# Kernel tuning notes

Measured on AMD Instinct MI355X. Metric: run time of the kernel, lower is better.

The kernel has to match this reference:

```python
"""Hybrid parallel-head-group backbone layer for a latent diffusion / flow-matching generator.

Inputs:
  x      (BATCH, SEQ, D_MODEL)     noisy latent tokens, flattened grid (row = t // GRID_W, col = t % GRID_W)
  c      (BATCH, D_MODEL)          per-sample conditioning vector (timestep + pooled condition)
  ctx    (BATCH, CTX_LEN, D_MODEL) context token sequence (un-noised prefix of the same trunk)
  c_ctx  (D_MODEL,)                learned constant modulation vector for context tokens
  per-layer weights stacked over DEPTH.
Output:
  (BATCH, SEQ, D_MODEL) updated latent stream.

Each layer: adaLN-modulated pre-RMSNorm -> one combined input projection whose columns are split
into two head groups: (A) 2-D neighbourhood attention (8x16 clamped window, learned 2-D relative
position bias, axial rotary on latent-latent scores, QK-norm, plus all context keys in the same
softmax) and (B) gated short convolution B * conv3(C * u). Each branch is multiplied by its own
SiLU gate path, outputs are concatenated and mapped by one output projection, then added to the
residual with the adaLN gate.
"""
import jax, jax.numpy as jnp
from jax import lax

D_MODEL = 1024
BATCH = 8
SEQ = 2048
DEPTH = 1

GRID_W = 64
CTX_LEN = 256
D_MIX = D_MODEL
D_ATTN = D_MIX // 2
D_CONV = D_MIX - D_ATTN
HEAD_DIM = 64
N_HEADS = D_ATTN // HEAD_DIM
WIN_H = 8
WIN_W = 16
CONV_K = 3
ROPE_THETA = 10000.0
RMS_EPS = 1e-6
SPLIT_POINTS = (D_ATTN, 2 * D_ATTN, 3 * D_ATTN, 4 * D_ATTN,
                4 * D_ATTN + D_CONV, 4 * D_ATTN + 2 * D_CONV, 4 * D_ATTN + 3 * D_CONV)
D_IN = 4 * D_ATTN + 4 * D_CONV


def rmsnorm(x, g):
    xf = x.astype(jnp.float32)
    y = xf * lax.rsqrt(jnp.mean(xf * xf, axis=-1, keepdims=True) + RMS_EPS)
    return (y * g.astype(jnp.float32)).astype(x.dtype)


def adaln(cond, w_ada, b_ada):
    m = jax.nn.silu(cond) @ w_ada + b_ada
    return jnp.split(m, 3, axis=-1)


def heads(t):
    return t.reshape(*t.shape[:-1], N_HEADS, HEAD_DIM)


def axial_rope(t, n_cols):
    S = t.shape[1]
    nf = HEAD_DIM // 4
    inv = ROPE_THETA ** (-jnp.arange(nf, dtype=jnp.float32) / nf)
    pos = jnp.arange(S, dtype=jnp.int32)
    row = (pos // n_cols).astype(jnp.float32)
    col = (pos % n_cols).astype(jnp.float32)
    ang = jnp.stack([row[:, None] * inv, col[:, None] * inv], axis=1)
    cos = jnp.cos(ang)[:, None, :, None, :]
    sin = jnp.sin(ang)[:, None, :, None, :]
    tf = t.astype(jnp.float32).reshape(*t.shape[:-1], 2, 2, nf)
    rot = jnp.stack([-tf[..., 1, :], tf[..., 0, :]], axis=-2)
    return (tf * cos + rot * sin).reshape(t.shape).astype(t.dtype)


def neighbourhood_attention(q, k, v, kc, vc, rpb):
    Bn, S, H, Dh = q.shape
    rows = S // GRID_W
    wh = min(WIN_H, rows)
    scale = Dh ** -0.5
    q_plain = q.reshape(Bn, rows, GRID_W, H, Dh)
    q_rot = axial_rope(q, GRID_W).reshape(Bn, rows, GRID_W, H, Dh)
    k_rot = axial_rope(k, GRID_W).reshape(Bn, rows, GRID_W, H, Dh)
    v_g = v.reshape(Bn, rows, GRID_W, H, Dh)
    qi = jnp.arange(rows)
    row_start = jnp.clip(qi - wh // 2, 0, rows - wh)
    row_idx = row_start[:, None] + jnp.arange(wh)[None, :]
    k_rows = k_rot[:, row_idx]
    v_rows = v_g[:, row_idx]
    cols = jnp.arange(GRID_W)
    col_start = jnp.clip(cols - WIN_W // 2, 0, GRID_W - WIN_W)
    col_valid = (cols[None, :] >= col_start[:, None]) & (cols[None, :] < col_start[:, None] + WIN_W)
    dr = row_idx - qi[:, None] + (WIN_H - 1)
    dc = jnp.clip(cols[None, :] - cols[:, None] + (WIN_W - 1), 0, 2 * WIN_W - 2)
    bias = rpb[:, dr[:, None, :, None], dc[None, :, None, :]].astype(jnp.float32)
    s_lat = jnp.einsum('biqhd,birkhd->bhiqrk', q_rot, k_rows,
                       preferred_element_type=jnp.float32) * scale + bias
    s_lat = jnp.where(col_valid[:, None, :], s_lat, -jnp.inf)
    s_ctx = jnp.einsum('biqhd,blhd->bhiql', q_plain, kc,
                       preferred_element_type=jnp.float32) * scale
    n_lat = wh * GRID_W
    s = jnp.concatenate([s_lat.reshape(*s_lat.shape[:4], n_lat), s_ctx], axis=-1)
    p = jax.nn.softmax(s, axis=-1).astype(v.dtype)
    p_lat = p[..., :n_lat].reshape(s_lat.shape)
    p_ctx = p[..., n_lat:]
    o = (jnp.einsum('bhiqrk,birkhd->biqhd', p_lat, v_rows)
         + jnp.einsum('bhiql,blhd->biqhd', p_ctx, vc))
    return o.reshape(Bn, S, H * Dh)


def context_attention(qc, kc, vc):
    Bn, L, H, Dh = qc.shape
    s = jnp.einsum('blhd,bmhd->bhlm', qc, kc, preferred_element_type=jnp.float32) * (Dh ** -0.5)
    p = jax.nn.softmax(s, axis=-1).astype(vc.dtype)
    return jnp.einsum('bhlm,bmhd->blhd', p, vc).reshape(Bn, L, H * Dh)


def centred_short_conv(u, w, b):
    L = u.shape[1]
    pad = CONV_K // 2
    up = jnp.pad(u, ((0, 0), (pad, pad), (0, 0)))
    y = b
    for i in range(CONV_K):
        y = y + up[:, i:i + L] * w[i]
    return y


def gated_short_conv(u, bg, cg, zc, conv_w, conv_b):
    return bg * centred_short_conv(cg * u, conv_w, conv_b) * jax.nn.silu(zc)


def hybrid_layer(x, ctx, c, c_ctx, w_ada, b_ada, norm_g, w_in, q_norm_g, k_norm_g,
                 rpb, conv_w, conv_b, w_out, update_ctx):
    shift, scale, gate = adaln(c, w_ada, b_ada)
    shift_c, scale_c, gate_c = adaln(c_ctx, w_ada, b_ada)
    h = rmsnorm(x, norm_g) * (1 + scale[:, None]) + shift[:, None]
    hc = rmsnorm(ctx, norm_g) * (1 + scale_c) + shift_c
    q, k, v, za, u, bg, cg, zc = jnp.split(h @ w_in, SPLIT_POINTS, axis=-1)
    q = rmsnorm(heads(q), q_norm_g)
    k = rmsnorm(heads(k), k_norm_g)
    if update_ctx:
        qc, kc, vc, zac, uc, bgc, cgc, zcc = jnp.split(hc @ w_in, SPLIT_POINTS, axis=-1)
    else:
        kc, vc = jnp.split(hc @ w_in[:, D_ATTN:3 * D_ATTN], 2, axis=-1)
    kc = rmsnorm(heads(kc), k_norm_g)
    vc = heads(vc)
    attn = neighbourhood_attention(q, k, heads(v), kc, vc, rpb) * jax.nn.silu(za)
    conv = gated_short_conv(u, bg, cg, zc, conv_w, conv_b)
    x_new = x + gate[:, None] * (jnp.concatenate([attn, conv], axis=-1) @ w_out)
    if update_ctx:
        qc = rmsnorm(heads(qc), q_norm_g)
        attn_c = context_attention(qc, kc, vc) * jax.nn.silu(zac)
        conv_c = gated_short_conv(uc, bgc, cgc, zcc, conv_w, conv_b)
        ctx_new = ctx + gate_c * (jnp.concatenate([attn_c, conv_c], axis=-1) @ w_out)
    else:
        ctx_new = ctx
    return x_new, ctx_new


def setup_inputs(seed: int = 0) -> dict:
    key = jax.random.key(seed)
    ks = jax.random.split(key, 14)
    f32 = jnp.float32
    x = jax.random.normal(ks[0], (BATCH, SEQ, D_MODEL), f32)
    c = jax.random.normal(ks[1], (BATCH, D_MODEL), f32)
    ctx = jax.random.normal(ks[2], (BATCH, CTX_LEN, D_MODEL), f32)
    c_ctx = jax.random.normal(ks[3], (D_MODEL,), f32)
    w_ada = jax.random.normal(ks[4], (DEPTH, D_MODEL, 3 * D_MODEL), f32) * (0.5 * D_MODEL ** -0.5)
    b_ada = jax.random.normal(ks[5], (DEPTH, 3 * D_MODEL), f32) * 0.01
    norm_g = 1.0 + 0.1 * jax.random.normal(ks[6], (DEPTH, D_MODEL), f32)
    w_in = jax.random.normal(ks[7], (DEPTH, D_MODEL, D_IN), f32) * D_MODEL ** -0.5
    q_norm_g = 1.0 + 0.1 * jax.random.normal(ks[8], (DEPTH, HEAD_DIM), f32)
    k_norm_g = 1.0 + 0.1 * jax.random.normal(ks[9], (DEPTH, HEAD_DIM), f32)
    rpb = 0.1 * jax.random.normal(ks[10], (DEPTH, N_HEADS, 2 * WIN_H - 1, 2 * WIN_W - 1), f32)
    conv_w = jax.random.normal(ks[11], (DEPTH, CONV_K, D_CONV), f32) * CONV_K ** -0.5
    conv_b = 0.01 * jax.random.normal(ks[12], (DEPTH, D_CONV), f32)
    w_out = jax.random.normal(ks[13], (DEPTH, D_MIX, D_MODEL), f32) * D_MIX ** -0.5
    return {"x": x, "c": c, "ctx": ctx, "c_ctx": c_ctx, "w_ada": w_ada, "b_ada": b_ada,
            "norm_g": norm_g, "w_in": w_in, "q_norm_g": q_norm_g, "k_norm_g": k_norm_g,
            "rpb": rpb, "conv_w": conv_w, "conv_b": conv_b, "w_out": w_out}


def reference(x, c, ctx, c_ctx, w_ada, b_ada, norm_g, w_in, q_norm_g, k_norm_g,
              rpb, conv_w, conv_b, w_out):
    for l in range(DEPTH):
        x, ctx = hybrid_layer(x, ctx, c, c_ctx, w_ada[l], b_ada[l], norm_g[l], w_in[l],
                              q_norm_g[l], k_norm_g[l], rpb[l], conv_w[l], conv_b[l], w_out[l],
                              update_ctx=(l < DEPTH - 1))
    return x
```

## Files before the change

kernel.hip:

```cpp
#include <hip/hip_runtime.h>
#include <hip/hip_cooperative_groups.h>
#include <cstdio>
#include <cstdint>
namespace cg = cooperative_groups;

#ifndef N_LAUNCH_MODE
#define N_LAUNCH_MODE 1
#endif

#ifndef PROBE_REP
#define PROBE_REP -1
#endif

#define LAS __attribute__((address_space(3)))
typedef unsigned short bf16_t;
typedef short bf16x8 __attribute__((ext_vector_type(8)));
typedef float f32x4 __attribute__((ext_vector_type(4)));
typedef float f32x2 __attribute__((ext_vector_type(2)));
typedef unsigned u32x4 __attribute__((ext_vector_type(4)));
typedef unsigned u32x2 __attribute__((ext_vector_type(2)));
typedef __bf16 bf16x2_t __attribute__((ext_vector_type(2)));

constexpr int NBATCH = 8, SEQ = 2048, DM = 1024, CTXL = 256, NH = 8, HD = 64;
constexpr int MLAT = NBATCH * SEQ, MCTX = NBATCH * CTXL, MTOT = MLAT + MCTX;
constexpr int DIN = 4096, NADA = 3072;
constexpr float RMS_EPS = 1e-6f;
constexpr float LOG2E = 1.4426950408889634f;

constexpr size_t MiB = 1u << 20;
constexpr size_t WS_WT = 0;
constexpr size_t WS_WO = 8 * MiB;
constexpr size_t WS_ADAP = 10 * MiB;
constexpr size_t WS_GATE = 11 * MiB;
constexpr size_t WS_ROPE = 11 * MiB + 65536;
constexpr size_t WS_BND = 11 * MiB + 131072;
constexpr size_t WS_BAR = 11 * MiB + 262144;
constexpr size_t BAR_BYTES = 16384;
constexpr int LDS_MISC = 147456 - 64;
constexpr size_t WS_XN = 12 * MiB;
constexpr size_t WS_QP = 48 * MiB;
constexpr size_t WS_QR = 64 * MiB;
constexpr size_t WS_KR = 80 * MiB;
constexpr size_t WS_KC = 96 * MiB;
constexpr size_t WS_VT = 98 * MiB;
constexpr size_t WS_ZA = 116 * MiB;
constexpr size_t WS_CG = 132 * MiB;
constexpr size_t WS_MIX = 164 * MiB;
constexpr size_t WS_END = 196 * MiB;

constexpr int LDS_BYTES = 147456;
constexpr int NTHREADS = 512;

struct Params {
    const float *x, *c, *ctx, *c_ctx, *w_ada, *b_ada, *norm_g, *w_in, *q_norm_g, *k_norm_g, *rpb, *conv_w, *conv_b, *w_out;
    float* out; unsigned char* ws; int ph_lo, ph_hi;
};

__device__ __forceinline__ unsigned cvtpk(float lo, float hi) { f32x2 v = {lo, hi}; bf16x2_t b = __builtin_convertvector(v, bf16x2_t); return __builtin_bit_cast(unsigned, b); }
__device__ __forceinline__ float bf2f(unsigned short h) { return __builtin_bit_cast(float, (unsigned)h << 16); }
__device__ __forceinline__ float silu_f(float v) { return v * __builtin_amdgcn_rcpf(1.0f + __builtin_amdgcn_exp2f(-v * LOG2E)); }
__device__ __forceinline__ float wave_sum(float v) {
#pragma unroll
    for (int o = 1; o < 64; o <<= 1) v += __shfl_xor(v, o);
    return v;
}

constexpr int BM = 256, BK = 64, HALF = 128, HTB = HALF * BK * 2, KDIM = 1024;
constexpr size_t TSTEP = (size_t)BM * KDIM * 2;
__device__ __forceinline__ int lds_byte(int r, int c) { const int st = (r >> 4) * 2 + (c >> 5), rr = r & 15, cc = c & 31, ob = rr * 64 + cc * 2; return st * 1024 + (ob ^ (((ob >> 9) & 1) << 5)); }
__device__ __forceinline__ void stage_rc(int b, int& R, int& C) { const int st = b / 1024, sb = b % 1024, swz = sb ^ (((sb >> 9) & 1) << 5); R = (st >> 1) * 16 + swz / 64; C = (st & 1) * 32 + (swz % 64) / 2; }
__device__ __forceinline__ int perm32(int rho) { const int n = rho >> 4, i = rho & 15; return 8 * (i >> 2) + 4 * n + (i & 3); }

struct Unit { const char* a; const char* b; int kind, pm, pn; };

struct EpiCtx {
    bf16_t *QP, *QR, *KR, *KC, *VT, *ZA, *CG;
    const float *gq, *gk, *rope;
    const float *x, *gate; float* out;
};

template <int PH>
__device__ __forceinline__ void epilogue(const f32x4 (&acc)[2][2][4][2], const Unit& u, int wr, int wc, int fr, int fq, const EpiCtx& E) {
    if constexpr (PH == 4) {
        const int b = (u.pm * BM) >> 11;
        const int c0 = u.pn * BM + wc * 32 + fq * 8;
        f32x4 gv[2][2];
#pragma unroll
        for (int bj = 0; bj < 2; ++bj)
#pragma unroll
            for (int n = 0; n < 2; ++n) gv[bj][n] = *(const f32x4*)(E.gate + b * DM + c0 + bj * HALF + 4 * n);
#pragma unroll
        for (int ai = 0; ai < 2; ++ai)
#pragma unroll
            for (int m = 0; m < 4; ++m) {
                const size_t off = (size_t)(u.pm * BM + ai * HALF + wr * 64 + m * 16 + fr) * DM + c0;
#pragma unroll
                for (int bj = 0; bj < 2; ++bj)
#pragma unroll
                    for (int n = 0; n < 2; ++n) {
                        const f32x4 xv = *(const f32x4*)(E.x + off + bj * HALF + 4 * n);
                        *(f32x4*)(E.out + off + bj * HALF + 4 * n) = xv + gv[bj][n] * acc[ai][bj][m][n];
                    }
            }
    } else {
        const int kind = u.kind;
        if (kind == 0 || kind == 1 || kind == 5) {
            const bool isq = (kind == 0);
            const float* g = isq ? E.gq : E.gk;
            const float qs = isq ? 0.125f * LOG2E : 1.0f;
            const int head = 4 * (u.pn & 1) + wc;
            f32x4 gv[2][2];
#pragma unroll
            for (int bj = 0; bj < 2; ++bj)
#pragma unroll
                for (int n = 0; n < 2; ++n) gv[bj][n] = *(const f32x4*)(g + 32 * bj + 16 * n + 4 * fq);
#pragma unroll
            for (int ai = 0; ai < 2; ++ai)
#pragma unroll
                for (int m = 0; m < 4; ++m) {
                    const int r = u.pm * BM + ai * HALF + wr * 64 + m * 16 + fr;
                    f32x4 v[2][2]; float ss = 0.f;
#pragma unroll
                    for (int bj = 0; bj < 2; ++bj)
#pragma unroll
                        for (int n = 0; n < 2; ++n) { v[bj][n] = acc[ai][bj][m][n]; const f32x4 t = v[bj][n] * v[bj][n]; ss += (t[0] + t[1]) + (t[2] + t[3]); }
                    ss += __shfl_xor(ss, 16); ss += __shfl_xor(ss, 32);
                    const float rinv = __builtin_amdgcn_rsqf(ss * (1.0f / 64.0f) + RMS_EPS) * qs;
#pragma unroll
                    for (int bj = 0; bj < 2; ++bj)
#pragma unroll
                        for (int n = 0; n < 2; ++n) v[bj][n] = v[bj][n] * rinv * gv[bj][n];
                    if (kind == 5) {
                        const int rc = r - MLAT, b = rc >> 8, l = rc & 255;
                        bf16_t* dst = E.KC + ((size_t)((b * NH + head) * CTXL + l)) * HD + fq * 16;
#pragma unroll
                        for (int bj = 0; bj < 2; ++bj) { u32x4 w; w.x = cvtpk(v[bj][0][0], v[bj][0][1]); w.y = cvtpk(v[bj][0][2], v[bj][0][3]); w.z = cvtpk(v[bj][1][0], v[bj][1][1]); w.w = cvtpk(v[bj][1][2], v[bj][1][3]); *(u32x4*)(dst + bj * 8) = w; }
                    } else {
                        const int b = r >> 11, t = r & 2047, grow = t >> 6, gcol = t & 63;
                        const size_t rowoff = ((size_t)((b * NH + head) * SEQ + t)) * HD + fq * 16;
                        if (isq) {
                            bf16_t* dst = E.QP + rowoff;
#pragma unroll
                            for (int bj = 0; bj < 2; ++bj) { u32x4 w; w.x = cvtpk(v[bj][0][0], v[bj][0][1]); w.y = cvtpk(v[bj][0][2], v[bj][0][3]); w.z = cvtpk(v[bj][1][0], v[bj][1][1]); w.w = cvtpk(v[bj][1][2], v[bj][1][3]); *(u32x4*)(dst + bj * 8) = w; }
                        }
                        bf16_t* dst = (isq ? E.QR : E.KR) + rowoff;
#pragma unroll
                        for (int bj = 0; bj < 2; ++bj) {
                            const int pos = bj ? gcol : grow;
                            const f32x4 cs = *(const f32x4*)(E.rope + pos * 16 + 4 * fq), sn = *(const f32x4*)(E.rope + 1024 + pos * 16 + 4 * fq);
                            const f32x4 o0 = v[bj][0] * cs - v[bj][1] * sn, o1 = v[bj][1] * cs + v[bj][0] * sn;
                            u32x4 w; w.x = cvtpk(o0[0], o0[1]); w.y = cvtpk(o0[2], o0[3]); w.z = cvtpk(o1[0], o1[1]); w.w = cvtpk(o1[2], o1[3]);
                            *(u32x4*)(dst + bj * 8) = w;
                        }
                    }
                }
        } else if (kind == 2) {
            const int c0 = (u.pn - 6) * BM + wc * 32 + fq * 8;
#pragma unroll
            for (int ai = 0; ai < 2; ++ai)
#pragma unroll
                for (int m = 0; m < 4; ++m) {
                    bf16_t* dst = E.ZA + (size_t)(u.pm * BM + ai * HALF + wr * 64 + m * 16 + fr) * 512 + c0;
#pragma unroll
                    for (int bj = 0; bj < 2; ++bj) {
                        const f32x4 a0 = acc[ai][bj][m][0], a1 = acc[ai][bj][m][1];
                        u32x4 w; w.x = cvtpk(silu_f(a0[0]), silu_f(a0[1])); w.y = cvtpk(silu_f(a0[2]), silu_f(a0[3])); w.z = cvtpk(silu_f(a1[0]), silu_f(a1[1])); w.w = cvtpk(silu_f(a1[2]), silu_f(a1[3]));
                        *(u32x4*)(dst + bj * HALF) = w;
                    }
                }
        } else if (kind == 3) {
            const int ch0 = (u.pn - 8) * 64 + wc * 16 + fq * 4;
#pragma unroll
            for (int ai = 0; ai < 2; ++ai)
#pragma unroll
                for (int m = 0; m < 4; ++m) {
                    const f32x4 uu = acc[ai][0][m][0], bg = acc[ai][0][m][1], cgv = acc[ai][1][m][0], zc = acc[ai][1][m][1];
                    const f32x4 cu = cgv * uu;
                    f32x4 gz;
#pragma unroll
                    for (int j = 0; j < 4; ++j) gz[j] = bg[j] * silu_f(zc[j]);
                    u32x4 w; w.x = cvtpk(cu[0], cu[1]); w.y = cvtpk(cu[2], cu[3]); w.z = cvtpk(gz[0], gz[1]); w.w = cvtpk(gz[2], gz[3]);
                    *(u32x4*)(E.CG + (size_t)(u.pm * BM + ai * HALF + wr * 64 + m * 16 + fr) * 1024 + ch0 * 2) = w;
                }
        } else {
            const int c0 = u.pn * BM + wc * 32 + fq * 8;
// ... 60 lines not shown
#define PG8_WAIT_V(n) asm volatile("s_waitcnt vmcnt(" #n ")" ::: "memory")
#define PG8_WAIT_L(n) asm volatile("s_waitcnt lgkmcnt(" #n ")" ::: "memory")
#define PG8_BAR __builtin_amdgcn_s_barrier()
#define PG8_SCHED __builtin_amdgcn_sched_barrier(0)
    Unit cur, nxt; int ui = 0;
    if (!S.next(0, cur)) return;
    f32x4 acc[2][2][4][2];
#pragma unroll
    for (int a = 0; a < 2; ++a)
#pragma unroll
        for (int b = 0; b < 2; ++b)
#pragma unroll
            for (int m = 0; m < 4; ++m)
#pragma unroll
                for (int n = 0; n < 2; ++n) acc[a][b][m][n] = (f32x4){0.f, 0.f, 0.f, 0.f};
    bf16x8 At[4][2], B0[2][2], B1[2][2];
    const char* cA = cur.a; const char* cB = cur.b;
    PG8_STAGE(PG8_SB(0, 0), cB, voffB); PG8_STAGE(PG8_SB(0, 1), cB + hstep, voffB); PG8_STAGE(PG8_SA(0, 0), cA, voffA); PG8_STAGE(PG8_SA(0, 1), cA + hstep, voffA);
    if (wr == 1) PG8_BAR;
    PG8_WAIT_V(2); PG8_BAR;
    PG8_STAGE(PG8_SB(1, 0), cB + kstep, voffB); PG8_STAGE(PG8_SA(1, 0), cA + kstep, voffA); PG8_STAGE(PG8_SB(1, 1), cB + hstep + kstep, voffB);
    PG8_WAIT_V(6); PG8_BAR;
    for (;;) {
        const bool has_next = S.next(ui + 1, nxt);
        const char* nA = has_next ? nxt.a : cA; const char* nB = has_next ? nxt.b : cB;
        for (int t = 0; t < nt; t += 2) {
            const bool last = (t == nt - 2);
            const char* a1 = cA + (size_t)(t + 1) * kstep;
            const char* a2 = last ? nA : cA + (size_t)(t + 2) * kstep; const char* b2 = last ? nB : cB + (size_t)(t + 2) * kstep;
            const char* a3 = a2 + kstep; const char* b3 = b2 + kstep;
            PG8_LDB(B0, 0, 0); PG8_LDB(B1, 0, 1); PG8_SCHED; PG8_LDA(At, 0, 0); PG8_STAGE(PG8_SA(1, 1), a1 + hstep, voffA);
            PG8_WAIT_V(8); PG8_WAIT_L(0); PG8_BAR; PG8_MMA(0, 0, At, B0); PG8_MMA(0, 1, At, B1); PG8_BAR; PG8_SCHED;
            PG8_LDA(At, 0, 1); PG8_STAGE(PG8_SB(0, 0), b2, voffB); PG8_STAGE(PG8_SB(0, 1), b2 + hstep, voffB); PG8_STAGE(PG8_SA(0, 0), a2, voffA);
            PG8_WAIT_V(8); PG8_WAIT_L(0); PG8_BAR; PG8_MMA(1, 0, At, B0); PG8_MMA(1, 1, At, B1); PG8_BAR; PG8_SCHED;
            PG8_LDB(B0, 1, 0); PG8_LDB(B1, 1, 1); PG8_SCHED; PG8_LDA(At, 1, 0); PG8_STAGE(PG8_SA(0, 1), a2 + hstep, voffA);
            PG8_WAIT_V(8); PG8_WAIT_L(0); PG8_BAR; PG8_MMA(0, 0, At, B0); PG8_MMA(0, 1, At, B1); PG8_BAR; PG8_SCHED;
            PG8_LDA(At, 1, 1); PG8_STAGE(PG8_SB(1, 0), b3, voffB); PG8_STAGE(PG8_SB(1, 1), b3 + hstep, voffB); PG8_STAGE(PG8_SA(1, 0), a3, voffA);
            PG8_WAIT_V(8); PG8_WAIT_L(0); PG8_BAR; PG8_MMA(1, 0, At, B0); PG8_MMA(1, 1, At, B1); PG8_BAR; PG8_SCHED;
        }
        if (wr == 0) PG8_BAR;
        epilogue<PH>(acc, cur, wr, wc, fr, fq, E);
        if (!has_next) break;
#pragma unroll
        for (int a = 0; a < 2; ++a)
#pragma unroll
            for (int b = 0; b < 2; ++b)
#pragma unroll
                for (int m = 0; m < 4; ++m)
#pragma unroll
                    for (int n = 0; n < 2; ++n) acc[a][b][m][n] = (f32x4){0.f, 0.f, 0.f, 0.f};
        cur = nxt; cA = nA; cB = nB; ++ui;
        if (wr == 1) PG8_BAR;
    }
    PG8_WAIT_V(0);
    PG8_BAR;
#undef PG8_SA
#undef PG8_SB
#undef PG8_STAGE
#undef PG8_LDA
#undef PG8_LDB
#undef PG8_MMA
#undef PG8_WAIT_V
#undef PG8_WAIT_L
#undef PG8_BAR
#undef PG8_SCHED
}

__device__ __forceinline__ int wt_dst_row(int c) {
    if (c < 1024) {
        const int base = c & ~511, local = c & 511, head = local >> 6, d = local & 63;
        const int pnl = head >> 2, wc = head & 3, bj = d >> 5, n = (d >> 4) & 1, f = d & 15, fq = f >> 2, j = f & 3;
        return base + pnl * 256 + 128 * bj + 32 * wc + 8 * fq + 4 * n + j;
    } else if (c < 2048) {
        return c;
    } else {
        const int type = (c - 2048) >> 9, ch = (c - 2048) & 511, ct = ch >> 6, chl = ch & 63;
        const int wc = chl >> 4, fq = (chl >> 2) & 3, j = chl & 3, bj = type >> 1, n = type & 1;
        return 2048 + ct * 256 + 128 * bj + 32 * wc + 8 * fq + 4 * n + j;
    }
}
template <bool PERMUTE>
__device__ __forceinline__ void p0_transpose_item(const float* W, int N, bf16_t* WT, LAS float* scr, int item, int lane) {
    const int nblk = N / 32, kb = item / nblk, nb = item % nblk, k0 = 64 * kb, n0 = 32 * nb;
#pragma unroll 8
    for (int i = 0; i < 32; ++i) { const int kk = 2 * i + (lane >> 5); scr[kk * 33 + (lane & 31)] = W[(size_t)(k0 + kk) * N + n0 + (lane & 31)]; }
    asm volatile("s_waitcnt lgkmcnt(0)" ::: "memory");
    const int c = lane & 7;
#pragma unroll
    for (int j = 0; j < 4; ++j) { const int n = (lane >> 3) + 8 * j; const LAS float* s = scr + (8 * c) * 33 + n;
        u32x4 o; o.x = cvtpk(s[0 * 33], s[1 * 33]); o.y = cvtpk(s[2 * 33], s[3 * 33]); o.z = cvtpk(s[4 * 33], s[5 * 33]); o.w = cvtpk(s[6 * 33], s[7 * 33]);
        const int drow = PERMUTE ? wt_dst_row(n0 + n) : (n0 + n);
        *(u32x4*)(WT + (size_t)drow * KDIM + k0 + 8 * c) = o; }
    asm volatile("s_waitcnt lgkmcnt(0)" ::: "memory");
}

__device__ __forceinline__ void phase0(const Params& p, LAS unsigned char* lds) {
    const int tid = threadIdx.x, lane = tid & 63, wave = __builtin_amdgcn_readfirstlane(tid >> 6);
    const int G = gridDim.x;
    LAS float* sc = (LAS float*)lds;
    LAS float* scr = (LAS float*)(lds + 40960 + wave * 8704);
    for (int idx = tid; idx < 9 * 1024; idx += NTHREADS) { const float v = idx < 8192 ? p.c[idx] : p.c_ctx[idx - 8192]; sc[idx] = v * (1.0f / (1.0f + __expf(-v))); }
    __syncthreads();
    bf16_t* WT = (bf16_t*)(p.ws + WS_WT); bf16_t* WO = (bf16_t*)(p.ws + WS_WO);
    float* ADAP = (float*)(p.ws + WS_ADAP);
    const int gw = wave * G + blockIdx.x, NGW = G * 8;
    constexpr int N_ADA = 768, N_TIN = (KDIM / 64) * (DIN / 32), N_TOUT = (KDIM / 64) * (DM / 32);
    for (int it = gw; it < N_ADA + N_TIN + N_TOUT; it += NGW) {
        if (it < N_ADA) {
            const int cgp = it % 96, kc = it / 96, col = cgp * 32 + (lane & 31), k0 = kc * 128 + (lane >> 5) * 64;
            float a[9];
#pragma unroll
            for (int r = 0; r < 9; ++r) a[r] = 0.f;
#pragma unroll 8
            for (int kk = 0; kk < 64; ++kk) {
                const float w = p.w_ada[(size_t)(k0 + kk) * NADA + col];
#pragma unroll
                for (int r = 0; r < 9; ++r) a[r] += sc[r * 1024 + k0 + kk] * w;
            }
#pragma unroll
            for (int r = 0; r < 9; ++r) { a[r] += __shfl_xor(a[r], 32); if (lane < 32) ADAP[(size_t)(kc * 9 + r) * NADA + col] = a[r]; }
        } else if (it < N_ADA + N_TIN) {
            p0_transpose_item<true>(p.w_in, DIN, WT, scr, it - N_ADA, lane);
        } else {
            p0_transpose_item<false>(p.w_out, DM, WO, scr, it - N_ADA - N_TIN, lane);
        }
    }
    if (blockIdx.x == 0) {
        float* rope = (float*)(p.ws + WS_ROPE);
        if (tid < 16) {
            double inv = 1.0; for (int i = 0; i < tid; ++i) inv *= 0.5623413251903491;
            const double a = (double)(float)inv;
            double s = 0.0, c = 0.0, term = 1.0;
            for (int n = 0; n < 24; ++n) { if ((n & 1) == 0) c += ((n & 2) ? -term : term); else s += ((n & 2) ? -term : term); term *= a / (double)(n + 1); }
            double cp = 1.0, sp = 0.0;
            for (int pos = 0; pos < 64; ++pos) { rope[pos * 16 + tid] = (float)cp; rope[1024 + pos * 16 + tid] = (float)sp; const double cn = cp * c - sp * s, sn = sp * c + cp * s; cp = cn; sp = sn; }
        }
        if (wave == 1) {
            float mq = fabsf(p.q_norm_g[lane]), mk = fabsf(p.k_norm_g[lane]), mr = 0.f;
            for (int i = lane; i < NH * 15 * 31; i += 64) mr = fmaxf(mr, fabsf(p.rpb[i]));
#pragma unroll
            for (int o = 1; o < 64; o <<= 1) { mq = fmaxf(mq, __shfl_xor(mq, o)); mk = fmaxf(mk, __shfl_xor(mk, o)); mr = fmaxf(mr, __shfl_xor(mr, o)); }
            if (lane == 0) *(float*)(p.ws + WS_BND) = (8.0f * mq * mk + mr) * LOG2E;
        }
    }
}

__device__ __forceinline__ void phase1(const Params& p, LAS unsigned char* lds) {
    const int tid = threadIdx.x, lane = tid & 63, wave = __builtin_amdgcn_readfirstlane(tid >> 6);
    LAS float* mult = (LAS float*)lds; LAS float* shf = (LAS float*)(lds + 4096);
    const float* ADAP = (const float*)(p.ws + WS_ADAP);
    bf16_t* XN = (bf16_t*)(p.ws + WS_XN); float* GATE = (float*)(p.ws + WS_GATE);
    for (int chunk = blockIdx.x; chunk < 288; chunk += gridDim.x) {
        const bool lat = chunk < 256; const int ci = lat ? (chunk >> 5) : 8;
        __syncthreads();
        for (int k = tid; k < 1024; k += NTHREADS) {
            float sh = p.b_ada[k], scl = p.b_ada[1024 + k];
#pragma unroll
            for (int kc = 0; kc < 8; ++kc) { sh += ADAP[(size_t)(kc * 9 + ci) * NADA + k]; scl += ADAP[(size_t)(kc * 9 + ci) * NADA + 1024 + k]; }
            mult[k] = p.norm_g[k] * (1.0f + scl); shf[k] = sh;
            if (lat && (chunk & 31) == 0) {
                float gt = p.b_ada[2048 + k];
#pragma unroll
                for (int kc = 0; kc < 8; ++kc) gt += ADAP[(size_t)(kc * 9 + ci) * NADA + 2048 + k];
                GATE[ci * DM + k] = gt;
            }
        }
        __syncthreads();
        const float* src = lat ? p.x + (size_t)chunk * 64 * DM : p.ctx + (size_t)(chunk - 256) * 64 * DM;
        bf16_t* dst = XN + (size_t)chunk * 64 * DM;
        for (int rr = wave; rr < 64; rr += 8) {
            const f32x4* xr = (const f32x4*)(src + (size_t)rr * DM) + lane;
            f32x4 v[4]; float s = 0.f;
#pragma unroll
            for (int j = 0; j < 4; ++j) { v[j] = xr[64 * j]; const f32x4 t = v[j] * v[j]; s += (t[0] + t[1]) + (t[2] + t[3]); }
            const float rinv = __builtin_amdgcn_rsqf(wave_sum(s) * (1.0f / DM) + RMS_EPS);
            u32x2* o8 = (u32x2*)(dst + (size_t)rr * DM) + lane;
#pragma unroll
            for (int j = 0; j < 4; ++j) {
                const f32x4 mu = *(const LAS f32x4*)(mult + 4 * lane + 256 * j), sv = *(const LAS f32x4*)(shf + 4 * lane + 256 * j);
                const f32x4 h = v[j] * rinv * mu + sv;
                u32x2 w; w.x = cvtpk(h[0], h[1]); w.y = cvtpk(h[2], h[3]); o8[64 * j] = w;
            }
        }
    }
}

constexpr int A_CH = 13, A_NS = 6, A_D = 5, A_RING = 32768, A_SLOT = 16384;
__device__ __forceinline__ int swz_k(int key) { return ((key >> 1) & 1) * 2 + ((key >> 3) & 1) * 4; }
__device__ __forceinline__ int swz_v(int d) { return ((d >> 1) & 1) * 2 + ((d >> 2) & 1) * 4; }

__device__ __forceinline__ void glds16(const void* gsrc, unsigned lds_dst) { unsigned keep;
    asm volatile("s_mov_b32 %0, m0\n\ts_mov_b32 m0, %2\n\ts_nop 0\n\tglobal_load_lds_dwordx4 %1, off\n\ts_mov_b32 m0, %0" : "=&s"(keep) : "v"(gsrc), "s"(lds_dst) : "memory"); }

template <bool LAT>
__device__ __forceinline__ void att_blk(const LAS unsigned char* kc, unsigned ko0, unsigned ko1, const LAS unsigned char* vc, unsigned vo,
                                        const bf16x8 q0, const bf16x8 q1, const LAS float* tb, float B2, unsigned vmask, f32x4 (&o)[4], float& lsum) {
    const bf16x8 k00 = *(const LAS bf16x8*)(kc + ko0), k01 = *(const LAS bf16x8*)(kc + ko1), k10 = *(const LAS bf16x8*)(kc + ko0 + 512), k11 = *(const LAS bf16x8*)(kc + ko1 + 512);
    bf16x8 vf[4];
#pragma unroll
    for (int db = 0; db < 4; ++db) vf[db] = *(const LAS bf16x8*)(vc + vo + db * 2048);
    const f32x4 zero4 = {0.f, 0.f, 0.f, 0.f};
    f32x4 s0 = __builtin_amdgcn_mfma_f32_16x16x32_bf16(k00, q0, zero4, 0, 0, 0); s0 = __builtin_amdgcn_mfma_f32_16x16x32_bf16(k01, q1, s0, 0, 0, 0);
    f32x4 s1 = __builtin_amdgcn_mfma_f32_16x16x32_bf16(k10, q0, zero4, 0, 0, 0); s1 = __builtin_amdgcn_mfma_f32_16x16x32_bf16(k11, q1, s1, 0, 0, 0);
    float pj[8];
#pragma unroll
    for (int j = 0; j < 8; ++j) {
        const float sv = (j < 4 ? s0[j] : s1[j - 4]);
        if (LAT) { const float e = __builtin_amdgcn_exp2f(sv + tb[j]); pj[j] = ((vmask >> j) & 1u) ? e : 0.f; }
        else pj[j] = __builtin_amdgcn_exp2f(sv - B2);
        lsum += pj[j];
    }
    u32x4 pw; pw.x = cvtpk(pj[0], pj[1]); pw.y = cvtpk(pj[2], pj[3]); pw.z = cvtpk(pj[4], pj[5]); pw.w = cvtpk(pj[6], pj[7]);
    const bf16x8 pb = __builtin_bit_cast(bf16x8, pw);
#pragma unroll
    for (int db = 0; db < 4; ++db) o[db] = __builtin_amdgcn_mfma_f32_16x16x32_bf16(vf[db], pb, o[db], 0, 0, 0);
}

__device__ __forceinline__ void phase3(const Params& p, LAS unsigned char* lds) {
    const int tid = threadIdx.x, lane = tid & 63, wave = __builtin_amdgcn_readfirstlane(tid >> 6);
    LAS float* btab = (LAS float*)lds;
    const float B2 = *(const float*)(p.ws + WS_BND);
    for (int idx = tid; idx < NH * 15 * 64; idx += NTHREADS) {
        const int c = idx & 63, hd = idx >> 6; const int dc = min(max(c - 16, 0), 30);
        btab[idx] = p.rpb[hd * 31 + dc] * LOG2E - B2;
    }
    __syncthreads();
    const int G = gridDim.x, x = blockIdx.x & 7, lb = blockIdx.x >> 3, nb = G >> 3;
    const bf16_t* QP = (const bf16_t*)(p.ws + WS_QP); const bf16_t* QR = (const bf16_t*)(p.ws + WS_QR);
    const bf16_t* KR = (const bf16_t*)(p.ws + WS_KR); const bf16_t* KC = (const bf16_t*)(p.ws + WS_KC);
    const bf16_t* VT = (const bf16_t*)(p.ws + WS_VT); const bf16_t* ZA = (const bf16_t*)(p.ws + WS_ZA);
    bf16_t* MIXo = (bf16_t*)(p.ws + WS_MIX);
    const unsigned lds0 = (unsigned)(size_t)lds;
    const int n_items = lb < 128 ? (128 - lb + nb - 1) / nb : 0;
    const int total = n_items * A_CH;
    const int ioff = wave >> 2, qc = wave & 3;
    const int q16 = lane & 15, quad = lane >> 4;
    const int qcol = qc * 16 + q16;
    const int cs = (qc == 0) ? 0 : (qc == 1) ? 8 : (qc == 2) ? 24 : 32;
    const int lo = min(max(qcol - 8, 0), 48);
    const int kcol0 = cs + 8 * quad;
    const int dcb = kcol0 - qcol + 15 + 16;
    unsigned vmask = 0;
#pragma unroll
    for (int j = 0; j < 8; ++j) { const int kc = kcol0 + j; if (kc >= lo && kc < lo + 16) vmask |= (1u << j); }
    const int keyl = cs + 8 * (q16 >> 2) + (q16 & 3), keyc = 8 * (q16 >> 2) + (q16 & 3);
    const unsigned ak0 = keyl * 128 + ((quad ^ swz_k(keyl)) * 16), ak1 = keyl * 128 + (((4 + quad) ^ swz_k(keyl)) * 16);
    const unsigned ck0 = keyc * 128 + ((quad ^ swz_k(keyc)) * 16), ck1 = keyc * 128 + (((4 + quad) ^ swz_k(keyc)) * 16);
    const unsigned av = q16 * 128 + ((((cs >> 3) + quad) ^ swz_v(q16)) * 16);
    const unsigned cv0 = q16 * 128 + ((quad ^ swz_v(q16)) * 16), cv1 = q16 * 128 + (((4 + quad) ^ swz_v(q16)) * 16);
    const int drow = wave * 8 + (lane >> 3), dsl = lane & 7;
    const size_t ksrc_off = (size_t)drow * HD + ((dsl ^ swz_k(drow)) * 8);
    const size_t vsrc_off = (size_t)drow * MTOT + ((dsl ^ swz_v(drow)) * 8);
#define A_ISSUE(seq_) do { const int _n = (seq_) / A_CH, _cj = (seq_) - _n * A_CH, _li = lb + _n * nb, _bh = 8 * x + (_li >> 4), _i0 = 2 * (_li & 15); \
        const int _b = _bh >> 3, _h = _bh & 7, _R0 = min(max(_i0 - 4, 0), 24); const int _slot = (seq_) % A_NS; \
        const bf16_t* _ks; const bf16_t* _vs; \
        if (_cj < 9) { const int _r = min(_R0 + _cj, 31); _ks = KR + ((size_t)_bh * SEQ + _r * 64) * HD + ksrc_off; _vs = VT + (size_t)(_h * HD) * MTOT + _b * SEQ + _r * 64 + vsrc_off; } \
        else { const int _c = _cj - 9; _ks = KC + ((size_t)_bh * CTXL + _c * 64) * HD + ksrc_off; _vs = VT + (size_t)(_h * HD) * MTOT + MLAT + _b * CTXL + _c * 64 + vsrc_off; } \
        glds16(_ks, (unsigned)__builtin_amdgcn_readfirstlane((int)(lds0 + A_RING + _slot * A_SLOT + wave * 1024))); \
        glds16(_vs, (unsigned)__builtin_amdgcn_readfirstlane((int)(lds0 + A_RING + _slot * A_SLOT + 8192 + wave * 1024))); } while (0)
#define A_LOADQ(n_) do { const int _li = lb + (n_) * nb, _bh = 8 * x + (_li >> 4), _i = 2 * (_li & 15) + ioff; \
        const size_t _qo = ((size_t)_bh * SEQ + _i * 64 + qcol) * HD + quad * 8; \
        qr0 = *(const bf16x8*)(QR + _qo); qr1 = *(const bf16x8*)(QR + _qo + 32); qp0 = *(const bf16x8*)(QP + _qo); qp1 = *(const bf16x8*)(QP + _qo + 32); } while (0)
    bf16x8 qr0, qr1, qp0, qp1;
    if (n_items > 0) A_LOADQ(0);
    for (int s = 0; s < A_D && s < total; ++s) A_ISSUE(s);
    f32x4 o[4]; float lsum = 0.f; u32x2 zz[4];
#pragma unroll
    for (int db = 0; db < 4; ++db) { o[db] = (f32x4){0.f, 0.f, 0.f, 0.f}; zz[db] = (u32x2){0u, 0u}; }
    int n = 0, cj = 0;
    for (int seq = 0; seq < total; ++seq) {
        const int rem = total - 1 - seq;
        if (rem >= 4) asm volatile("s_waitcnt vmcnt(8)" ::: "memory");
        else if (rem == 3) asm volatile("s_waitcnt vmcnt(6)" ::: "memory");
        else if (rem == 2) asm volatile("s_waitcnt vmcnt(4)" ::: "memory");
        else if (rem == 1) asm volatile("s_waitcnt vmcnt(2)" ::: "memory");
        else asm volatile("s_waitcnt vmcnt(0)" ::: "memory");
        __builtin_amdgcn_s_barrier();
        asm volatile("" ::: "memory");
        if (seq + A_D < total) A_ISSUE(seq + A_D);
        const int li = lb + n * nb, bh = 8 * x + (li >> 4), i0 = 2 * (li & 15), i = i0 + ioff, b = bh >> 3, h = bh & 7;
        const LAS unsigned char* kc = lds + A_RING + (seq % A_NS) * A_SLOT; const LAS unsigned char* vc = kc + 8192;
        if (cj < 9) {
            const int R0 = min(max(i0 - 4, 0), 24), rowu = R0 + cj, rsw = min(max(i - 4, 0), 24);
            if (rowu >= rsw && rowu < rsw + 8) {
                const int dr = rowu - i + 7;
                att_blk<true>(kc, ak0, ak1, vc, av, qr0, qr1, btab + (h * 15 + dr) * 64 + dcb, B2, vmask, o, lsum);
            }
        } else {
            if (cj == 9) {
                const size_t tok = (size_t)b * SEQ + i * 64 + qcol;
#pragma unroll
                for (int db = 0; db < 4; ++db) zz[db] = *(const u32x2*)(ZA + tok * 512 + h * HD + 16 * db + 4 * quad);
            }
            att_blk<false>(kc, ck0, ck1, vc, cv0, qp0, qp1, nullptr, B2, 0u, o, lsum);
            att_blk<false>(kc + 4096, ck0, ck1, vc, cv1, qp0, qp1, nullptr, B2, 0u, o, lsum);
        }
        if (++cj == A_CH) {
            lsum += __shfl_xor(lsum, 16); lsum += __shfl_xor(lsum, 32);
            const float inv = 1.0f / lsum;
            const size_t tok = (size_t)b * SEQ + i * 64 + qcol;
#pragma unroll
            for (int db = 0; db < 4; ++db) {
                const float z0 = __builtin_bit_cast(float, zz[db].x << 16), z1 = __builtin_bit_cast(float, zz[db].x & 0xffff0000u), z2 = __builtin_bit_cast(float, zz[db].y << 16), z3 = __builtin_bit_cast(float, zz[db].y & 0xffff0000u);
                u32x2 w; w.x = cvtpk(o[db][0] * inv * z0, o[db][1] * inv * z1); w.y = cvtpk(o[db][2] * inv * z2, o[db][3] * inv * z3);
                *(u32x2*)(MIXo + tok * DM + h * HD + 16 * db + 4 * quad) = w;
                o[db] = (f32x4){0.f, 0.f, 0.f, 0.f};
            }
            lsum = 0.f; cj = 0; ++n;
            if (n < n_items) A_LOADQ(n);
        }
    }
#undef A_ISSUE
#undef A_LOADQ
    __syncthreads();
}
__device__ __forceinline__ void phase3_conv(const Params& p) {
    const int tid = threadIdx.x, G = gridDim.x;
    const bf16_t* CG = (const bf16_t*)(p.ws + WS_CG); bf16_t* MIX = (bf16_t*)(p.ws + WS_MIX);
    const int g = tid & 127, sub = tid >> 7;
    const f32x4 w0 = *(const f32x4*)(p.conv_w + 4 * g), w1 = *(const f32x4*)(p.conv_w + 512 + 4 * g), w2 = *(const f32x4*)(p.conv_w + 1024 + 4 * g), cb = *(const f32x4*)(p.conv_b + 4 * g);
#define LO16(u) __builtin_bit_cast(float, (u) << 16)
#define HI16(u) __builtin_bit_cast(float, (u) & 0xffff0000u)
    for (int chunk = blockIdx.x; chunk < MLAT / 32; chunk += G) {
        const int tok0 = chunk * 32 + sub * 8, t0 = tok0 & (SEQ - 1);
        const bf16_t* src = CG + (size_t)tok0 * 1024 + g * 8;
        u32x4 cur[8]; u32x2 pv = {0u, 0u}, nv = {0u, 0u};
#pragma unroll
        for (int k = 0; k < 8; ++k) cur[k] = *(const u32x4*)(src + (size_t)k * 1024);
        if (t0 > 0) pv = *(const u32x2*)(src - 1024);
        if (t0 + 8 < SEQ) nv = *(const u32x2*)(src + 8 * 1024);
        f32x4 cprev = {LO16(pv.x), HI16(pv.x), LO16(pv.y), HI16(pv.y)};
        f32x4 cc = {LO16(cur[0].x), HI16(cur[0].x), LO16(cur[0].y), HI16(cur[0].y)};
#pragma unroll
        for (int k = 0; k < 8; ++k) {
            const u32x2 nx = (k < 7) ? (u32x2){cur[k < 7 ? k + 1 : 7].x, cur[k < 7 ? k + 1 : 7].y} : nv;
            const f32x4 cn = {LO16(nx.x), HI16(nx.x), LO16(nx.y), HI16(nx.y)};
            const f32x4 gz = {LO16(cur[k].z), HI16(cur[k].z), LO16(cur[k].w), HI16(cur[k].w)};
            const f32x4 y = gz * (cb + w0 * cprev + w1 * cc + w2 * cn);
            u32x2 w; w.x = cvtpk(y[0], y[1]); w.y = cvtpk(y[2], y[3]);
            *(u32x2*)(MIX + (size_t)(tok0 + k) * DM + 512 + 4 * g) = w;
            cprev = cc; cc = cn;
        }
    }
#undef LO16
#undef HI16
}

#define XB_TMO      128
#define XB_XCNT(j)  (256  + 64 * (j))
#define XB_XSUB(j)  (1280 + 64 * (j))
#define XB_XGEN(j)  (2304 + 64 * (j))
#define XB_TOP      3328
#define XB_TOPGEN   3392
#define XCD_BAR_WORDS 3456
#define XB_SPIN_CAP (1u << 18)
__device__ __forceinline__ unsigned xb_ld(unsigned* p)              { return __hip_atomic_load(p, __ATOMIC_RELAXED, __HIP_MEMORY_SCOPE_AGENT); }
__device__ __forceinline__ unsigned xb_add(unsigned* p, unsigned v) { return __hip_atomic_fetch_add(p, v, __ATOMIC_RELAXED, __HIP_MEMORY_SCOPE_AGENT); }
__device__ __forceinline__ unsigned xb_xcc_id() { return (unsigned)__builtin_amdgcn_s_getreg((3 << 11) | 20) & 0xFu; }
#define XB_SPIN(cond, bar) do { unsigned _sp = 0; while (cond) { __builtin_amdgcn_s_sleep(1); \
    if ((++_sp & 255u) == 0u) { if (xb_ld(&(bar)[XB_TMO])) break; if (_sp > XB_SPIN_CAP) { atomicAdd(&(bar)[XB_TMO], 1u); break; } } } } while (0)
struct XcdBarrier { unsigned* bar; unsigned x; volatile LAS unsigned* st; };
__device__ __forceinline__ XcdBarrier xcd_barrier_post(unsigned* bar, volatile LAS unsigned* st) {
    XcdBarrier b; b.bar = bar; b.x = xb_xcc_id(); b.st = st;
    if (threadIdx.x == 0) (void)xb_add(&bar[XB_XCNT(b.x)], 1u);
    return b;
}
__device__ __forceinline__ void xcd_barrier_complete(unsigned* bar, unsigned x, unsigned& nloc, unsigned& nx) {
    const unsigned G = gridDim.x * gridDim.y * gridDim.z;
    unsigned sum, cnt, mine, sp = 0u;
    for (;;) {
        sum = 0u; cnt = 0u; mine = 0u;
#pragma unroll
        for (unsigned j = 0; j < 16; ++j) { const unsigned c = xb_ld(&bar[XB_XCNT(j)]); sum += c; cnt += (c > 0u) ? 1u : 0u; mine = (j == x) ? c : mine; }
        if (sum == G) break;
        __builtin_amdgcn_s_sleep(1);
        if ((++sp & 255u) == 0u) { if (xb_ld(&bar[XB_TMO])) break; if (sp > XB_SPIN_CAP) { atomicAdd(&bar[XB_TMO], 1u); break; } }
    }
    nloc = mine > 0u ? mine : 1u; nx = cnt > 0u ? cnt : 1u;
}
__device__ __forceinline__ void xcd_barrier(const XcdBarrier& b) {
    asm volatile("s_waitcnt vmcnt(0)" ::: "memory");
    __syncthreads();
    if (threadIdx.x == 0) {
        unsigned* bar = b.bar;
        __builtin_amdgcn_s_waitcnt(0);
        unsigned nloc = b.st[0], nx = b.st[1];
        if (nloc == 0u) { xcd_barrier_complete(bar, b.x, nloc, nx); b.st[0] = nloc; b.st[1] = nx; }
        const unsigned old = xb_add(&bar[XB_XSUB(b.x)], 1u);
        const unsigned gen = old / nloc;
        if (old + 1u == (gen + 1u) * nloc) {
            __builtin_amdgcn_fence(__ATOMIC_RELEASE, "agent");
            asm volatile("s_waitcnt vmcnt(0)" ::: "memory");
            const unsigned og = xb_add(&bar[XB_TOP], 1u);
            const unsigned tg = og / nx;
            if (og + 1u == (tg + 1u) * nx) xb_add(&bar[XB_TOPGEN], 1u);
            else XB_SPIN(xb_ld(&bar[XB_TOPGEN]) == tg, bar);
// ... 81 lines not shown
```

Measured before the change: 377.2 us.

## Restructure prologue phases and batch residual-epilogue loads with nontemporal access

Phase 0 now computes SiLU of the conditioning per item into per-wave scratch instead of a block-wide LDS preload. It splits the adaLN matvec into twice as many partial-sum chunks, relocating the ADAP buffer to make room. Phase 1 fuses latent and context normalisation into one loop that loads multiple rows in flight, and the weight-transpose loads are batched into registers before the LDS writes. The final residual epilogue issues grouped nontemporal loads and stores to improve memory-level parallelism. An unused async Q-load macro is also added.

```diff
diff --git a/kernel.hip b/kernel.hip
--- a/kernel.hip
+++ b/kernel.hip
@@ -30,7 +30,7 @@
 constexpr size_t MiB = 1u << 20;
 constexpr size_t WS_WT = 0;
 constexpr size_t WS_WO = 8 * MiB;
-constexpr size_t WS_ADAP = 10 * MiB;
+constexpr size_t WS_ADAP = 196 * MiB;
 constexpr size_t WS_GATE = 11 * MiB;
 constexpr size_t WS_ROPE = 11 * MiB + 65536;
 constexpr size_t WS_BND = 11 * MiB + 131072;
@@ -46,7 +46,7 @@
 constexpr size_t WS_ZA = 116 * MiB;
 constexpr size_t WS_CG = 132 * MiB;
 constexpr size_t WS_MIX = 164 * MiB;
-constexpr size_t WS_END = 196 * MiB;
+constexpr size_t WS_END = 198 * MiB;
 
 constexpr int LDS_BYTES = 147456;
 constexpr int NTHREADS = 512;
@@ -89,18 +89,28 @@
         for (int bj = 0; bj < 2; ++bj)
 #pragma unroll
             for (int n = 0; n < 2; ++n) gv[bj][n] = *(const f32x4*)(E.gate + b * DM + c0 + bj * HALF + 4 * n);
+        const float* __restrict__ xp = E.x; float* __restrict__ op = E.out;
 #pragma unroll
         for (int ai = 0; ai < 2; ++ai)
 #pragma unroll
-            for (int m = 0; m < 4; ++m) {
-                const size_t off = (size_t)(u.pm * BM + ai * HALF + wr * 64 + m * 16 + fr) * DM + c0;
-#pragma unroll
-                for (int bj = 0; bj < 2; ++bj)
-#pragma unroll
-                    for (int n = 0; n < 2; ++n) {
-                        const f32x4 xv = *(const f32x4*)(E.x + off + bj * HALF + 4 * n);
-                        *(f32x4*)(E.out + off + bj * HALF + 4 * n) = xv + gv[bj][n] * acc[ai][bj][m][n];
-                    }
+            for (int mp = 0; mp < 2; ++mp) {
+                f32x4 xv[2][2][2];
+#pragma unroll
+                for (int mm = 0; mm < 2; ++mm) {
+                    const size_t off = (size_t)(u.pm * BM + ai * HALF + wr * 64 + (2 * mp + mm) * 16 + fr) * DM + c0;
+#pragma unroll
+                    for (int bj = 0; bj < 2; ++bj)
+#pragma unroll
+                        for (int n = 0; n < 2; ++n) xv[mm][bj][n] = __builtin_nontemporal_load((const f32x4*)(xp + off + bj * HALF + 4 * n));
+                }
+#pragma unroll
+                for (int mm = 0; mm < 2; ++mm) {
+                    const size_t off = (size_t)(u.pm * BM + ai * HALF + wr * 64 + (2 * mp + mm) * 16 + fr) * DM + c0;
+#pragma unroll
+                    for (int bj = 0; bj < 2; ++bj)
+#pragma unroll
+                        for (int n = 0; n < 2; ++n) __builtin_nontemporal_store(xv[mm][bj][n] + gv[bj][n] * acc[ai][bj][2 * mp + mm][n], (f32x4*)(op + off + bj * HALF + 4 * n));
+                }
             }
     } else {
         const int kind = u.kind;
@@ -327,8 +337,15 @@
 template <bool PERMUTE>
 __device__ __forceinline__ void p0_transpose_item(const float* W, int N, bf16_t* WT, LAS float* scr, int item, int lane) {
     const int nblk = N / 32, kb = item / nblk, nb = item % nblk, k0 = 64 * kb, n0 = 32 * nb;
-#pragma unroll 8
-    for (int i = 0; i < 32; ++i) { const int kk = 2 * i + (lane >> 5); scr[kk * 33 + (lane & 31)] = W[(size_t)(k0 + kk) * N + n0 + (lane & 31)]; }
+    const int loff = (lane >> 5) * N + (lane & 31);
+#pragma unroll
+    for (int hh = 0; hh < 2; ++hh) {
+        float tv[16];
+#pragma unroll
+        for (int i = 0; i < 16; ++i) { const float* wu = W + (size_t)(k0 + 2 * (16 * hh + i)) * N + n0; tv[i] = wu[loff]; }
+#pragma unroll
+        for (int i = 0; i < 16; ++i) scr[(2 * (16 * hh + i) + (lane >> 5)) * 33 + (lane & 31)] = tv[i];
+    }
     asm volatile("s_waitcnt lgkmcnt(0)" ::: "memory");
     const int c = lane & 7;
 #pragma unroll
@@ -342,28 +359,30 @@
 __device__ __forceinline__ void phase0(const Params& p, LAS unsigned char* lds) {
     const int tid = threadIdx.x, lane = tid & 63, wave = __builtin_amdgcn_readfirstlane(tid >> 6);
     const int G = gridDim.x;
-    LAS float* sc = (LAS float*)lds;
-    LAS float* scr = (LAS float*)(lds + 40960 + wave * 8704);
-    for (int idx = tid; idx < 9 * 1024; idx += NTHREADS) { const float v = idx < 8192 ? p.c[idx] : p.c_ctx[idx - 8192]; sc[idx] = v * (1.0f / (1.0f + __expf(-v))); }
-    __syncthreads();
+    LAS float* scr = (LAS float*)(lds + wave * 8704);
     bf16_t* WT = (bf16_t*)(p.ws + WS_WT); bf16_t* WO = (bf16_t*)(p.ws + WS_WO);
     float* ADAP = (float*)(p.ws + WS_ADAP);
     const int gw = wave * G + blockIdx.x, NGW = G * 8;
-    constexpr int N_ADA = 768, N_TIN = (KDIM / 64) * (DIN / 32), N_TOUT = (KDIM / 64) * (DM / 32);
+    constexpr int N_ADA = 1536, N_TIN = (KDIM / 64) * (DIN / 32), N_TOUT = (KDIM / 64) * (DM / 32);
     for (int it = gw; it < N_ADA + N_TIN + N_TOUT; it += NGW) {
         if (it < N_ADA) {
-            const int cgp = it % 96, kc = it / 96, col = cgp * 32 + (lane & 31), k0 = kc * 128 + (lane >> 5) * 64;
+            const int cgp = it % 96, kc = it / 96, col = cgp * 32 + (lane & 31), kh = (lane >> 5) * 32, k0 = kc * 64;
+#pragma unroll
+            for (int r = 0; r < 9; ++r) { const float v = (r < 8) ? p.c[r * 1024 + k0 + lane] : p.c_ctx[k0 + lane]; scr[r * 64 + lane] = v * (1.0f / (1.0f + __expf(-v))); }
+            asm volatile("s_waitcnt lgkmcnt(0)" ::: "memory");
             float a[9];
 #pragma unroll
             for (int r = 0; r < 9; ++r) a[r] = 0.f;
-#pragma unroll 8
-            for (int kk = 0; kk < 64; ++kk) {
-                const float w = p.w_ada[(size_t)(k0 + kk) * NADA + col];
-#pragma unroll
-                for (int r = 0; r < 9; ++r) a[r] += sc[r * 1024 + k0 + kk] * w;
+            const float* wp = p.w_ada + (size_t)(k0 + kh) * NADA + col;
+#pragma unroll 16
+            for (int kk = 0; kk < 32; ++kk) {
+                const float w = wp[(size_t)kk * NADA];
+#pragma unroll
+                for (int r = 0; r < 9; ++r) a[r] += scr[r * 64 + kh + kk] * w;
             }
 #pragma unroll
             for (int r = 0; r < 9; ++r) { a[r] += __shfl_xor(a[r], 32); if (lane < 32) ADAP[(size_t)(kc * 9 + r) * NADA + col] = a[r]; }
+            asm volatile("s_waitcnt lgkmcnt(0)" ::: "memory");
         } else if (it < N_ADA + N_TIN) {
             p0_transpose_item<true>(p.w_in, DIN, WT, scr, it - N_ADA, lane);
         } else {
@@ -390,43 +409,57 @@
     }
 }
 
+template <int NR>
+__device__ __forceinline__ void p1_rows(const float* src0, bf16_t* dst0, const LAS float* mult, const LAS float* shf, int lane) {
+    f32x4 v[NR][4];
+#pragma unroll
+    for (int r = 0; r < NR; ++r)
+#pragma unroll
+        for (int j = 0; j < 4; ++j) v[r][j] = __builtin_nontemporal_load((const f32x4*)(src0 + (size_t)r * DM) + lane + 64 * j);
+#pragma unroll
+    for (int r = 0; r < NR; ++r) {
+        float s = 0.f;
+#pragma unroll
+        for (int j = 0; j < 4; ++j) { const f32x4 t = v[r][j] * v[r][j]; s += (t[0] + t[1]) + (t[2] + t[3]); }
+        const float rinv = __builtin_amdgcn_rsqf(wave_sum(s) * (1.0f / DM) + RMS_EPS);
+        u32x2* o8 = (u32x2*)(dst0 + (size_t)r * DM) + lane;
+#pragma unroll
+        for (int j = 0; j < 4; ++j) {
+            const f32x4 mu = *(const LAS f32x4*)(mult + 4 * lane + 256 * j), sv = *(const LAS f32x4*)(shf + 4 * lane + 256 * j);
+            const f32x4 h = v[r][j] * rinv * mu + sv;
+            u32x2 w; w.x = cvtpk(h[0], h[1]); w.y = cvtpk(h[2], h[3]); o8[64 * j] = w;
+        }
+    }
+}
 __device__ __forceinline__ void phase1(const Params& p, LAS unsigned char* lds) {
     const int tid = threadIdx.x, lane = tid & 63, wave = __builtin_amdgcn_readfirstlane(tid >> 6);
-    LAS float* mult = (LAS float*)lds; LAS float* shf = (LAS float*)(lds + 4096);
+    LAS float* multL = (LAS float*)lds; LAS float* shfL = (LAS float*)(lds + 4096); LAS float* multC = (LAS float*)(lds + 8192); LAS float* shfC = (LAS float*)(lds + 12288);
     const float* ADAP = (const float*)(p.ws + WS_ADAP);
     bf16_t* XN = (bf16_t*)(p.ws + WS_XN); float* GATE = (float*)(p.ws + WS_GATE);
-    for (int chunk = blockIdx.x; chunk < 288; chunk += gridDim.x) {
-        const bool lat = chunk < 256; const int ci = lat ? (chunk >> 5) : 8;
+    for (int slot = blockIdx.x; slot < 256; slot += gridDim.x) {
+        const int ci = slot >> 5;
         __syncthreads();
         for (int k = tid; k < 1024; k += NTHREADS) {
-            float sh = p.b_ada[k], scl = p.b_ada[1024 + k];
-#pragma unroll
-            for (int kc = 0; kc < 8; ++kc) { sh += ADAP[(size_t)(kc * 9 + ci) * NADA + k]; scl += ADAP[(size_t)(kc * 9 + ci) * NADA + 1024 + k]; }
-            mult[k] = p.norm_g[k] * (1.0f + scl); shf[k] = sh;
-            if (lat && (chunk & 31) == 0) {
+            float sh = p.b_ada[k], scl = p.b_ada[1024 + k], shc = sh, sclc = scl;
+#pragma unroll
+            for (int kc = 0; kc < 16; ++kc) {
+                sh += ADAP[(size_t)(kc * 9 + ci) * NADA + k]; scl += ADAP[(size_t)(kc * 9 + ci) * NADA + 1024 + k];
+                shc += ADAP[(size_t)(kc * 9 + 8) * NADA + k]; sclc += ADAP[(size_t)(kc * 9 + 8) * NADA + 1024 + k];
+            }
+            const float g = p.norm_g[k];
+            multL[k] = g * (1.0f + scl); shfL[k] = sh; multC[k] = g * (1.0f + sclc); shfC[k] = shc;
+            if ((slot & 31) == 0) {
                 float gt = p.b_ada[2048 + k];
 #pragma unroll
-                for (int kc = 0; kc < 8; ++kc) gt += ADAP[(size_t)(kc * 9 + ci) * NADA + 2048 + k];
+                for (int kc = 0; kc < 16; ++kc) gt += ADAP[(size_t)(kc * 9 + ci) * NADA + 2048 + k];
                 GATE[ci * DM + k] = gt;
             }
         }
         __syncthreads();
-        const float* src = lat ? p.x + (size_t)chunk * 64 * DM : p.ctx + (size_t)(chunk - 256) * 64 * DM;
-        bf16_t* dst = XN + (size_t)chunk * 64 * DM;
-        for (int rr = wave; rr < 64; rr += 8) {
-            const f32x4* xr = (const f32x4*)(src + (size_t)rr * DM) + lane;
-            f32x4 v[4]; float s = 0.f;
-#pragma unroll
-            for (int j = 0; j < 4; ++j) { v[j] = xr[64 * j]; const f32x4 t = v[j] * v[j]; s += (t[0] + t[1]) + (t[2] + t[3]); }
-            const float rinv = __builtin_amdgcn_rsqf(wave_sum(s) * (1.0f / DM) + RMS_EPS);
-            u32x2* o8 = (u32x2*)(dst + (size_t)rr * DM) + lane;
-#pragma unroll
-            for (int j = 0; j < 4; ++j) {
-                const f32x4 mu = *(const LAS f32x4*)(mult + 4 * lane + 256 * j), sv = *(const LAS f32x4*)(shf + 4 * lane + 256 * j);
-                const f32x4 h = v[j] * rinv * mu + sv;
-                u32x2 w; w.x = cvtpk(h[0], h[1]); w.y = cvtpk(h[2], h[3]); o8[64 * j] = w;
-            }
-        }
+        const size_t r0 = (size_t)slot * 64 + wave * 8;
+        p1_rows<4>(p.x + r0 * DM, XN + r0 * DM, multL, shfL, lane);
+        p1_rows<4>(p.x + (r0 + 4) * DM, XN + (r0 + 4) * DM, multL, shfL, lane);
+        { const size_t rc = (size_t)slot * 8 + wave; p1_rows<1>(p.ctx + rc * DM, XN + ((size_t)MLAT + rc) * DM, multC, shfC, lane); }
     }
 }
 
@@ -436,6 +469,9 @@
 
 __device__ __forceinline__ void glds16(const void* gsrc, unsigned lds_dst) { unsigned keep;
     asm volatile("s_mov_b32 %0, m0\n\ts_mov_b32 m0, %2\n\ts_nop 0\n\tglobal_load_lds_dwordx4 %1, off\n\ts_mov_b32 m0, %0" : "=&s"(keep) : "v"(gsrc), "s"(lds_dst) : "memory"); }
+
+__device__ __forceinline__ void gload16_async(bf16x8& dst, const void* ptr) { asm volatile("global_load_dwordx4 %0, %1, off" : "+v"(dst) : "v"(ptr) : "memory"); }
+__device__ __forceinline__ void gload8_async(u32x2& dst, const void* ptr) { asm volatile("global_load_dwordx2 %0, %1, off" : "+v"(dst) : "v"(ptr) : "memory"); }
 
 template <bool LAT>
 __device__ __forceinline__ void att_blk(const LAS unsigned char* kc, unsigned ko0, unsigned ko1, const LAS unsigned char* vc, unsigned vo,
@@ -506,6 +542,9 @@
 #define A_LOADQ(n_) do { const int _li = lb + (n_) * nb, _bh = 8 * x + (_li >> 4), _i = 2 * (_li & 15) + ioff; \
         const size_t _qo = ((size_t)_bh * SEQ + _i * 64 + qcol) * HD + quad * 8; \
         qr0 = *(const bf16x8*)(QR + _qo); qr1 = *(const bf16x8*)(QR + _qo + 32); qp0 = *(const bf16x8*)(QP + _qo); qp1 = *(const bf16x8*)(QP + _qo + 32); } while (0)
+#define A_LOADQ_ASYNC(n_) do { const int _li = lb + (n_) * nb, _bh = 8 * x + (_li >> 4), _i = 2 * (_li & 15) + ioff; \
+        const size_t _qo = ((size_t)_bh * SEQ + _i * 64 + qcol) * HD + quad * 8; \
+        gload16_async(qn0, QR + _qo); gload16_async(qn1, QR + _qo + 32); gload16_async(qn2, QP + _qo); gload16_async(qn3, QP + _qo + 32); } while (0)
     bf16x8 qr0, qr1, qp0, qp1;
     if (n_items > 0) A_LOADQ(0);
     for (int s = 0; s < A_D && s < total; ++s) A_ISSUE(s);
@@ -533,9 +572,9 @@
             }
         } else {
             if (cj == 9) {
-                const size_t tok = (size_t)b * SEQ + i * 64 + qcol;
-#pragma unroll
-                for (int db = 0; db < 4; ++db) zz[db] = *(const u32x2*)(ZA + tok * 512 + h * HD + 16 * db + 4 * quad);
+                const size_t tokz = (size_t)b * SEQ + i * 64 + qcol;
+#pragma unroll
+                for (int db = 0; db < 4; ++db) zz[db] = *(const u32x2*)(ZA + tokz * 512 + h * HD + 16 * db + 4 * quad);
             }
             att_blk<false>(kc, ck0, ck1, vc, cv0, qp0, qp1, nullptr, B2, 0u, o, lsum);
             att_blk<false>(kc + 4096, ck0, ck1, vc, cv1, qp0, qp1, nullptr, B2, 0u, o, lsum);
@@ -557,6 +596,7 @@
     }
 #undef A_ISSUE
 #undef A_LOADQ
+#undef A_LOADQ_ASYNC
     __syncthreads();
 }
 __device__ __forceinline__ void phase3_conv(const Params& p) {
```

Result: faster. 360.3 us (-4.5%).
